# Kernel optimization log

Hardware: AMD Instinct MI355X
Metric: run time of the kernel (lower is better)

Reference implementation:

```python
import jax
import jax.numpy as jnp
from jax import lax
import numpy as np

D_MODEL = 1024
BATCH = 16
SEQ = 2048
DEPTH = 2

N_AB = (DEPTH + 1) // 2
N_CD = DEPTH // 2
D_FF = 4 * D_MODEL
EPS = 1e-5
SHORT_CONV = 3

RW_HEADS = 8
RW_HEAD = 64
RW_DIM = RW_HEADS * RW_HEAD
RW_DECAY_RANK = 64
RW_AAA_RANK = 64
RW_GATE_RANK = 128
RW_COLS = 3 * RW_DIM + RW_DECAY_RANK + RW_AAA_RANK + RW_GATE_RANK
RW_GN_EPS = 64e-5

MB_HEADDIM = 64
MB_HEADS = 16
MB_DIM = MB_HEADS * MB_HEADDIM
MB_GROUPS = 2
MB_HPG = MB_HEADS // MB_GROUPS
MB_STATE = 128
MB_CHUNK = 128
MB_XBC = MB_DIM + 2 * MB_GROUPS * MB_STATE
MB_COLS = MB_DIM + MB_XBC + 2 * MB_HEADS

AB_IN = RW_COLS + MB_COLS
AB_OUT = RW_DIM + MB_DIM

S5_GROUP = 16
S5_GROUPS = 32
S5_DIM = S5_GROUP * S5_GROUPS
S5_STATE = 64

ML_HEADS = 8
ML_HEAD = 128
ML_DIM = ML_HEADS * ML_HEAD
ML_BLOCK = 4
ML_CHUNK = 64
ML_COLS = 2 * ML_DIM + 4 * ML_HEADS

CD_IN = S5_DIM + ML_COLS
CD_OUT = S5_DIM + ML_DIM


def _split(t, sizes):
    return jnp.split(t, np.cumsum(sizes)[:-1].tolist(), axis=-1)


def rmsnorm(x, w):
    xf = x.astype(jnp.float32)
    y = xf * lax.rsqrt(jnp.mean(xf * xf, axis=-1, keepdims=True) + EPS)
    return (y * w.astype(jnp.float32)).astype(x.dtype)


def head_norm(x, w, eps):
    xf = x.astype(jnp.float32)
    xc = xf - jnp.mean(xf, axis=-1, keepdims=True)
    y = xc * lax.rsqrt(jnp.mean(xc * xc, axis=-1, keepdims=True) + eps)
    return y.reshape(x.shape[:-2] + (-1,)) * w.astype(jnp.float32)


def to_dirs(t):
    return jnp.stack([t, jnp.flip(t, axis=1)])


def flip_dir1(t):
    return jnp.stack([t[0], jnp.flip(t[1], axis=1)])


def merge_dirs(t):
    return t.reshape((-1,) + t.shape[2:])


def centred_shift(y, mu):
    prev = jnp.pad(y[:, :-1], ((0, 0), (1, 0), (0, 0)))
    nxt = jnp.pad(y[:, 1:], ((0, 0), (0, 1), (0, 0)))
    return y + mu[0] * (prev - y) + mu[1] * (nxt - y)


def centred_dwconv(x, w, b):
    K, C = w.shape
    out = lax.conv_general_dilated(
        x, w[:, None, :], window_strides=(1,), padding=[((K - 1) // 2, (K - 1) // 2)],
        dimension_numbers=("NWC", "WIO", "NWC"), feature_group_count=C)
    return out + b


def rwkv7_scan(r, w, k, v, a, b):
    n, H, K = r.shape[1], r.shape[2], r.shape[3]

    def step(state, inp):
        r_t, w_t, k_t, v_t, a_t, b_t = inp
        sa = jnp.einsum("nhvk,nhk->nhv", state, a_t)
        state = (state * w_t[:, :, None, :] + sa[..., None] * b_t[:, :, None, :]
                 + v_t[..., None] * k_t[:, :, None, :])
        return state, jnp.einsum("nhvk,nhk->nhv", state, r_t)

    _, y = lax.scan(step, jnp.zeros((n, H, K, K), r.dtype), (r, w, k, v, a, b))
    return y


def rwkv7_mixer(cols, mu, w0, w2, a0, a2, g2, k_k, k_a, r_k, ln_w):
    bsz, seq, _ = cols.shape
    cols = centred_shift(cols, mu).astype(jnp.float32)
    r, k, v, w_lr, a_lr, g_lr = _split(
        cols, [RW_DIM, RW_DIM, RW_DIM, RW_DECAY_RANK, RW_AAA_RANK, RW_GATE_RANK])
    heads = lambda t: t.reshape(t.shape[:-1] + (RW_HEADS, RW_HEAD))
    w_log = -jax.nn.softplus(-(w0[:, None, None, :]
                               + jnp.einsum("bsr,drc->dbsc", jnp.tanh(w_lr), w2))) - 0.5
    decay = jnp.exp(-jnp.exp(w_log))
    a = jax.nn.sigmoid(a0 + a_lr @ a2)
    g = jax.nn.sigmoid(g_lr) @ g2
    kk = heads(k * k_k)
    kk = kk * lax.rsqrt(jnp.maximum(jnp.sum(kk * kk, axis=-1, keepdims=True), 1e-12))
    k = k * (1.0 + (a - 1.0) * k_a)
    r_h, k_h, v_h, a_h = heads(r), heads(k), heads(v), heads(a)
    tm = lambda t: jnp.swapaxes(merge_dirs(t), 0, 1)
    y = rwkv7_scan(tm(to_dirs(r_h)), tm(flip_dir1(heads(decay))), tm(to_dirs(k_h)),
                   tm(to_dirs(v_h)), tm(to_dirs(-kk)), tm(to_dirs(kk * a_h)))
    y = flip_dir1(jnp.swapaxes(y, 0, 1).reshape(2, bsz, seq, RW_HEADS, RW_HEAD)).sum(0)
    y = head_norm(y, ln_w, RW_GN_EPS)
    bonus = (jnp.sum(r_h * k_h * r_k, axis=-1, keepdims=True) * v_h).reshape(bsz, seq, RW_DIM)
    return (y + bonus) * g


def segsum_exp(a):
    T = a.shape[-1]
    cs = jnp.cumsum(a, axis=-1)
    tri = jnp.tril(jnp.ones((T, T), bool))
    return jnp.exp(jnp.where(tri, cs[..., :, None] - cs[..., None, :], -jnp.inf))


def ssd_chunked(xdt, la, bm, cm, chunk):
    n, S, G, E, P = xdt.shape
    N = bm.shape[-1]
    nc = S // chunk
    xdt = xdt.reshape(n, nc, chunk, G, E, P)
    bm = bm.reshape(n, nc, chunk, G, N)
    cm = cm.reshape(n, nc, chunk, G, N)
    la = jnp.moveaxis(la.reshape(n, nc, chunk, G, E), (3, 4), (1, 2))
    a_cs = jnp.cumsum(la, axis=-1)
    scores = jnp.einsum("nclgd,ncsgd->ngcls", cm, bm)
    m = scores[:, :, None] * segsum_exp(la)
    y_diag = jnp.einsum("ngecls,ncsgep->nclgep", m, xdt)
    decay_states = jnp.exp(a_cs[..., -1:] - a_cs)
    states = jnp.einsum("nclgd,ngecl,nclgep->ncgepd", bm, decay_states, xdt)
    states = jnp.concatenate([jnp.zeros_like(states[:, :1]), states], axis=1)
    chunk_decay = segsum_exp(jnp.pad(a_cs[..., -1], ((0, 0), (0, 0), (0, 0), (1, 0))))
    states = jnp.einsum("ngezc,ncgepd->nzgepd", chunk_decay, states)[:, :-1]
    y_off = jnp.einsum("nclgd,ncgepd,ngecl->nclgep", cm, states, jnp.exp(a_cs))
    return (y_diag + y_off).reshape(n, S, G, E, P)


def mamba2_mixer(cols, conv_w, conv_b, dt_bias, A_log, Dskip, norm_w):
    bsz, seq, _ = cols.shape
    f32 = jnp.float32
    z, xbc, dt = _split(cols, [MB_DIM, MB_XBC, 2 * MB_HEADS])
    xbc = jax.nn.silu(centred_dwconv(xbc, conv_w, conv_b))
    xs, bm, cm = _split(xbc, [MB_DIM, MB_GROUPS * MB_STATE, MB_GROUPS * MB_STATE])
    xs = xs.reshape(bsz, seq, MB_GROUPS, MB_HPG, MB_HEADDIM).astype(f32)
    bm = bm.reshape(bsz, seq, MB_GROUPS, MB_STATE).astype(f32)
    cm = cm.reshape(bsz, seq, MB_GROUPS, MB_STATE).astype(f32)
    dt = jax.nn.softplus(dt.reshape(bsz, seq, 2, MB_HEADS).astype(f32) + dt_bias.astype(f32))
    dt = flip_dir1(jnp.moveaxis(dt, 2, 0)).reshape(2, bsz, seq, MB_GROUPS, MB_HPG)
    A = -jnp.exp(A_log.astype(f32)).reshape(2, 1, 1, MB_GROUPS, MB_HPG)
    xdt = to_dirs(xs) * dt[..., None]
    y = ssd_chunked(merge_dirs(xdt), merge_dirs(dt * A), merge_dirs(to_dirs(bm)),
                    merge_dirs(to_dirs(cm)), MB_CHUNK)
    y = flip_dir1(y.reshape((2, bsz) + y.shape[1:])).sum(0)
    y = y + Dskip.reshape(MB_GROUPS, MB_HPG, 1) * xs
    y = (y.reshape(bsz, seq, MB_DIM) * jax.nn.silu(z.astype(f32)))
    y = y.reshape(bsz, seq, MB_GROUPS, MB_DIM // MB_GROUPS)
    y = y * lax.rsqrt(jnp.mean(y * y, axis=-1, keepdims=True) + EPS)
    return y.reshape(bsz, seq, MB_DIM) * norm_w


def _s5_combine(e1, e2):
    a1r, a1i, b1r, b1i = e1
    a2r, a2i, b2r, b2i = e2
    return (a2r * a1r - a2i * a1i, a2r * a1i + a2i * a1r,
            a2r * b1r - a2i * b1i + b2r, a2r * b1i + a2i * b1r + b2i)


def s5_mixer(u, A_re, A_im, log_dt, B_re, B_im, C_re, C_im, Dskip, glu_w, glu_b):
    bsz, seq, _ = u.shape
    f32 = jnp.float32
    uf = u.astype(f32)
    ug = uf.reshape(bsz, seq, S5_GROUPS, S5_GROUP)
    Bre, Bim = B_re.astype(f32), B_im.astype(f32)
    y = Dskip * uf
    for d in range(2):
        dt = jnp.exp(log_dt[d].astype(f32))[:, None]
        ar = jnp.minimum(A_re[d].astype(f32), -1e-4)
        ai = A_im[d].astype(f32)
        mag = jnp.exp(dt * ar)
        abr, abi = mag * jnp.cos(dt * ai), mag * jnp.sin(dt * ai)
        den = ar * ar + ai * ai
        fr = ((abr - 1.0) * ar + abi * ai) / den
        fi = (abi * ar - (abr - 1.0) * ai) / den
        bbr = fr[..., None] * Bre - fi[..., None] * Bim
        bbi = fr[..., None] * Bim + fi[..., None] * Bre
        ud = ug if d == 0 else jnp.flip(ug, axis=1)
        bur = jnp.einsum("bsgm,gpm->bsgp", ud, bbr)
        bui = jnp.einsum("bsgm,gpm->bsgp", ud, bbi)
        a_shape = (1, seq, S5_GROUPS, S5_STATE)
        _, _, xr, xi = lax.associative_scan(
            _s5_combine, (jnp.broadcast_to(abr, a_shape), jnp.broadcast_to(abi, a_shape), bur, bui),
            axis=1)
        yd = (jnp.einsum("bsgp,gmp->bsgm", xr, C_re[d].astype(f32))
              - jnp.einsum("bsgp,gmp->bsgm", xi, C_im[d].astype(f32)))
        if d == 1:
            yd = jnp.flip(yd, axis=1)
        y = y + yd.reshape(bsz, seq, S5_DIM)
    y = jax.nn.gelu(y)
    return y * jax.nn.sigmoid(y @ glu_w + glu_b)


def mlstm_chunkwise(q, k, v, log_i, log_f, chunk):
    n, S, H, dh = q.shape
    nc = S // chunk

    def to_chunks(t):
        t = t.reshape((n, nc, chunk, H) + t.shape[3:])
        return jnp.moveaxis(t, (1, 3), (0, 2))

    tri = jnp.tril(jnp.ones((chunk, chunk), bool))

    def step(carry, inp):
        C, nv, m = carry
        qc, kc, vc, li, lf = inp
        b = jnp.cumsum(lf, axis=-1)
        log_d = jnp.where(tri, b[..., :, None] - b[..., None, :] + li[..., None, :], -jnp.inf)
        inter = b + m[..., None]
        m_t = jnp.maximum(jnp.max(log_d, axis=-1), inter)
# ... rest of the reference not shown
```

## Files before the change

kernel.hip:

```cpp
#include <hip/hip_runtime.h>
#include <hip/hip_cooperative_groups.h>
#include <stdint.h>
#include <cstdio>
namespace cg = cooperative_groups;

typedef unsigned short bf16_t;
typedef short bf16x8 __attribute__((ext_vector_type(8)));
typedef float f32x4 __attribute__((ext_vector_type(4)));
typedef unsigned u32x4 __attribute__((ext_vector_type(4)));
typedef unsigned u32x2 __attribute__((ext_vector_type(2)));

#define DI __device__ __forceinline__
#define LANEID() ((int)__builtin_amdgcn_mbcnt_hi(~0u, __builtin_amdgcn_mbcnt_lo(~0u, 0u)))
#define TIDX (c.wid * 64 + LANEID())
#define MFMA16(a, b, c) __builtin_amdgcn_mfma_f32_16x16x32_bf16((a), (b), (c), 0, 0, 0)

constexpr int NTOK = 32768, SEQ = 2048;
constexpr size_t MiB = 1ull << 20;
constexpr size_t OFF_WABIN = 0;
constexpr size_t OFF_WABOUT = OFF_WABIN + 4480ull * 1024 * 2;
constexpr size_t OFF_W1 = OFF_WABOUT + 1024ull * 1536 * 2;
constexpr size_t OFF_W2 = OFF_W1 + 2ull * 4096 * 1024 * 2;
constexpr size_t OFF_WCDIN = OFF_W2 + 2ull * 4096 * 1024 * 2;
constexpr size_t OFF_WCDOUT = OFF_WCDIN + 2688ull * 1024 * 2;
// ... 351 lines not shown
  DI float* Wl() const { return P() + 192; }
  DI float* Mt() const { return P() + 256; }
  DI float* gl() const { return P() + 320; }
  f32x4 acc[NVB][2];
  int lane, w, fr, fq;
  DI void init(char* smem, int tid_) {
    sm = smem;
    lane = tid_ & 63; w = tid_ >> 6; fr = lane & 15; fq = lane >> 4;
    for (int i = tid_; i < DV * QP / 2; i += 256) ((unsigned*)St())[i] = 0u;
#pragma unroll
    for (int vb = 0; vb < NVB; ++vb) { acc[vb][0] = (f32x4){0.f, 0.f, 0.f, 0.f}; acc[vb][1] = (f32x4){0.f, 0.f, 0.f, 0.f}; }
  }
  DI bf16x8 gather(const bf16_t* base, int pitch, int r0, int col) const { bf16x8 r;
#pragma unroll
    for (int jj = 0; jj < 8; ++jj) r[jj] = (short)base[(r0 + jj) * pitch + col];
    return r; }
  DI void compute_y(f32x4 (&y)[NVB]) {
    bf16x8 qa[4];
#pragma unroll
    for (int ks = 0; ks < 4; ++ks) qa[ks] = *(const bf16x8*)(Qs() + (w * 16 + fr) * QP + ks * 32 + fq * 8);
#pragma unroll
    for (int nb = 0; nb < 4; ++nb) {
      f32x4 g = (f32x4){0.f, 0.f, 0.f, 0.f};
      if (nb <= w) {
#pragma unroll
        for (int ks = 0; ks < 4; ++ks) { const bf16x8 kb = *(const bf16x8*)(Ks() + (nb * 16 + fr) * QP + ks * 32 + fq * 8); g = MFMA16(qa[ks], kb, g); }
      }
      const int s = nb * 16 + fr; const float qs = Qv()[s];
#pragma unroll
      for (int j = 0; j < 4; ++j) { const int t = w * 16 + fq * 4 + j; const float m = (s <= t) ? g[j] * __expf(P()[t] - qs) : 0.f; Ms()[t * MP + s] = f2bf(m); }
    }
    __syncthreads();
#pragma unroll
    for (int vb = 0; vb < NVB; ++vb) y[vb] = (f32x4){0.f, 0.f, 0.f, 0.f};
#pragma unroll
    for (int ks = 0; ks < 4; ++ks)
      {
#pragma unroll
        for (int vb = 0; vb < NVB; ++vb) { const bf16x8 sb = *(const bf16x8*)(St() + (vb * 16 + fr) * QP + ks * 32 + fq * 8); y[vb] = MFMA16(qa[ks], sb, y[vb]); } __builtin_amdgcn_sched_barrier(0); }
    float sc[4];
#pragma unroll
    for (int j = 0; j < 4; ++j) sc[j] = __expf(I()[w * 16 + fq * 4 + j]);
#pragma unroll
    for (int vb = 0; vb < NVB; ++vb)
#pragma unroll
      for (int j = 0; j < 4; ++j) y[vb][j] *= sc[j];
#pragma unroll
    for (int k2 = 0; k2 < 2; ++k2) {
      if (k2 * 32 <= w * 16 + 15) {
        const bf16x8 ma = *(const bf16x8*)(Ms() + (w * 16 + fr) * MP + k2 * 32 + fq * 8);
#pragma unroll
        for (int vb = 0; vb < NVB; ++vb) { const bf16x8 vf = gather(Vs(), VP, k2 * 32 + fq * 8, vb * 16 + fr); y[vb] = MFMA16(ma, vf, y[vb]); __builtin_amdgcn_sched_barrier(0); }
      }
    }
  }
  DI void update() {
    __syncthreads();
    const float g = __expf(gl()[0]);
#pragma unroll
    for (int vb = 0; vb < NVB; ++vb) { acc[vb][0] *= g; acc[vb][1] *= g; }
#pragma unroll
    for (int k2 = 0; k2 < 2; ++k2) {
      const int s0 = k2 * 32 + fq * 8;
      float wsc[8];
#pragma unroll
      for (int jj = 0; jj < 8; ++jj) wsc[jj] = __expf(Wl()[s0 + jj]);
      const bf16x8 kb0 = gather(Ks(), QP, s0, (2 * w) * 16 + fr), kb1 = gather(Ks(), QP, s0, (2 * w + 1) * 16 + fr);
#pragma unroll
      for (int vb = 0; vb < NVB; ++vb) {
        bf16x8 va;
#pragma unroll
        for (int jj = 0; jj < 8; ++jj) va[jj] = (short)f2bf(bf2f(Vs()[(s0 + jj) * VP + vb * 16 + fr]) * wsc[jj]);
        acc[vb][0] = MFMA16(va, kb0, acc[vb][0]); acc[vb][1] = MFMA16(va, kb1, acc[vb][1]);
        __builtin_amdgcn_sched_barrier(0);
      }
    }
#pragma unroll
    for (int vb = 0; vb < NVB; ++vb)
#pragma unroll
      for (int nn = 0; nn < 2; ++nn)
#pragma unroll
        for (int j = 0; j < 4; ++j) St()[(vb * 16 + fq * 4 + j) * QP + (2 * w + nn) * 16 + fr] = f2bf(acc[vb][nn][j]);
    __syncthreads();
  }
};

DI void mamba_item(const Ctx& c, int item, char* smem) {
  const Params& p = c.p; (void)p;
  const int dir = item >> 8, b = (item >> 4) & 15, head = item & 15, gq = head >> 3;
  const int tid = TIDX;
  Gla<64> G; G.init(smem, tid);
  const bf16_t* raw = (const bf16_t*)(p.ws + OFF_R2);
  const bf16_t* BC = (const bf16_t*)(p.ws + OFF_XN + 32 * MiB);
  bf16_t* Y = (bf16_t*)p.out + (size_t)dir * NTOK * 1024;
  const float Aneg = -expf(p.mb_A_log[dir * 16 + head]), dtb = p.mb_dt_bias[dir * 16 + head];
  const int cvi = tid & 7, tg = tid >> 3, xc = head * 64 + cvi * 8;
  u32x4 px[4]; bf16_t pdt[2] = {0, 0}; bf16_t pdts = 0;
#define MB_LOADBC(c_) do { \
    _Pragma("unroll") for (int i = 0; i < 8; ++i) { const int v_ = tid + i * 256, s_ = v_ >> 5, cv_ = v_ & 31, st_ = (c_) * 64 + s_, t_ = dir ? (SEQ - 1 - st_) : st_; \
      pbc[i] = ld8(BC + ((size_t)b * SEQ + t_) * 512 + (cv_ < 16 ? 256 + gq * 128 + cv_ * 8 : gq * 128 + (cv_ - 16) * 8)); } } while (0)
#define MB_PREFETCH(c_) do { \
    { const int tb_ = dir ? (SEQ - 1 - ((c_) * 64 + tg * 2 + 1)) : ((c_) * 64 + tg * 2); \
      _Pragma("unroll") for (int j = 0; j < 4; ++j) { const int t_ = tb_ - 1 + j; px[j] = (t_ >= 0 && t_ < SEQ) ? ld8(raw + ((size_t)b * SEQ + t_) * 2592 + 1024 + xc) : (u32x4){0u, 0u, 0u, 0u}; } \
      pdt[0] = raw[((size_t)b * SEQ + tb_) * 2592 + 2560 + dir * 16 + head]; pdt[1] = raw[((size_t)b * SEQ + tb_ + 1) * 2592 + 2560 + dir * 16 + head]; } \
    if (tid < 64) { const int st_ = (c_) * 64 + tid, t_ = dir ? (SEQ - 1 - st_) : st_; pdts = raw[((size_t)b * SEQ + t_) * 2592 + 2560 + dir * 16 + head]; } } while (0)
  MB_PREFETCH(0);
  for (int c = 0; c < SEQ / 64; ++c) {
    u32x4 pbc[8];
    MB_LOADBC(c);
    { asm volatile("" ::: "memory");
      float cw0[8], cw1[8], cw2[8], cbv[8];
#pragma unroll
      for (int j = 0; j < 8; ++j) { cw0[j] = p.mb_conv_w[xc + j]; cw1[j] = p.mb_conv_w[1536 + xc + j]; cw2[j] = p.mb_conv_w[3072 + xc + j]; cbv[j] = p.mb_conv_b[xc + j]; }
      float R[4][8];
#pragma unroll
      for (int j = 0; j < 4; ++j) unpack8(px[j], R[j]);
#pragma unroll
      for (int i = 0; i < 2; ++i) {
        const int pi = dir ? (1 - i) : i;
        const float dt = softplusf_(bf2f(pdt[dir ? (1 - i) : i]) + dtb);
        float o[8];
#pragma unroll
        for (int j = 0; j < 8; ++j) o[j] = dt * siluf_(cbv[j] + cw0[j] * R[pi][j] + cw1[j] * R[pi + 1][j] + cw2[j] * R[pi + 2][j]);
        *(u32x4*)(G.Vs() + (tg * 2 + i) * G.VP + cvi * 8) = pack8(o);
      } }
    if (tid < 64) {
      const int s = tid;
      const float dt = softplusf_(bf2f(pdts) + dtb);
      const float cs = wave_incl_sum(dt * Aneg, s); const float csl = __shfl(cs, 63);
      G.P()[s] = cs; G.Qv()[s] = cs; G.I()[s] = cs; G.Wl()[s] = csl - cs; if (s == 0) G.gl()[0] = csl;
    }
#pragma unroll
    for (int i = 0; i < 8; ++i) { const int v = tid + i * 256, s = v >> 5, cv = v & 31; *(u32x4*)((cv < 16 ? G.Qs() : G.Ks()) + s * G.QP + (cv & 15) * 8) = pbc[i]; }
    if (c + 1 < SEQ / 64) MB_PREFETCH(c + 1);
    __syncthreads();
    f32x4 y[4];
    G.compute_y(y);
#pragma unroll
    for (int vb = 0; vb < 4; ++vb)
#pragma unroll
      for (int j = 0; j < 4; ++j) { const int s = G.w * 16 + G.fq * 4 + j, st = c * 64 + s, t = dir ? (SEQ - 1 - st) : st; Y[((size_t)b * SEQ + t) * 1024 + head * 64 + vb * 16 + G.fr] = f2bf(y[vb][j]); }
    G.update();
  }
#undef MB_PREFETCH
#undef MB_LOADBC
}

DI void mlstm_item(const Ctx& c, int item, char* smem) {
  const Params& p = c.p; (void)p;
  const int half = item & 1, head = (item >> 1) & 7, b = (item >> 4) & 15, dir = item >> 8;
  const int tid = TIDX;
  Gla<80> G; G.init(smem, tid);
  float* Wl_ = (float*)(smem + Gla<80>::BYTES);
  for (int i = tid; i < 128; i += 256) { const int ch = head * 128 + i; Wl_[i] = p.ml_conv_w[ch]; Wl_[128 + i] = p.ml_conv_w[1024 + ch]; Wl_[256 + i] = p.ml_conv_w[2048 + ch]; Wl_[384 + i] = p.ml_conv_b[ch]; }
  for (int i = tid; i < 512; i += 256) { Wl_[512 + i] = p.ml_wq[head * 512 + i]; Wl_[1024 + i] = p.ml_wk[head * 512 + i] * 0.08838834764831845f; Wl_[1536 + i] = p.ml_wv[head * 512 + i]; }
  if (tid < 64) { for (int j = 0; j < 16; ++j) G.Vs()[tid * G.VP + 64 + j] = (j == 0) ? (bf16_t)0x3f80 : (bf16_t)0; }
  const bf16_t* raw = (const bf16_t*)(p.ws + OFF_MLRAW);
  bf16_t* H = (bf16_t*)(p.ws + OFF_HFB) + (size_t)dir * NTOK * 1024;
  const float ib = p.ml_i_b[dir * 8 + head], fb = p.ml_f_b[dir * 8 + head];
  const int cvi = tid & 15, tg = tid >> 4, ch = head * 128 + cvi * 8;
  float mprev = 0.f;
  u32x4 px[6]; bf16_t pgi = 0, pgf = 0;
#define ML_PREFETCH(c_) do { const int tb_ = dir ? (SEQ - 1 - ((c_) * 64 + tg * 4 + 3)) : ((c_) * 64 + tg * 4); \
    _Pragma("unroll") for (int j = 0; j < 6; ++j) { const int t_ = tb_ - 1 + j; px[j] = (t_ >= 0 && t_ < SEQ) ? ld8(raw + ((size_t)b * SEQ + t_) * 2080 + ch) : (u32x4){0u, 0u, 0u, 0u}; } \
    if (tid < 64) { const int st_ = (c_) * 64 + tid, t_ = dir ? (SEQ - 1 - st_) : st_; const size_t tok_ = (size_t)b * SEQ + t_; pgi = raw[tok_ * 2080 + 2048 + dir * 8 + head]; pgf = raw[tok_ * 2080 + 2064 + dir * 8 + head]; } } while (0)
  ML_PREFETCH(0);
  __syncthreads();
  for (int c = 0; c < SEQ / 64; ++c) {
    {
#pragma unroll
      for (int i = 0; i < 4; ++i) {
        float prv[8], cur[8], nxt[8];
        { const u32x4 a = dir ? px[3 - i] : px[i], bq = dir ? px[4 - i] : px[i + 1], cq = dir ? px[5 - i] : px[i + 2]; unpack8(a, prv); unpack8(bq, cur); unpack8(cq, nxt); }
        float xcv[8], q[8], k[8], v[8];
#pragma unroll
        for (int j4 = 0; j4 < 2; ++j4) {
          const f32x4 w0 = *(const f32x4*)(Wl_ + cvi * 8 + j4 * 4), w1 = *(const f32x4*)(Wl_ + 128 + cvi * 8 + j4 * 4), w2 = *(const f32x4*)(Wl_ + 256 + cvi * 8 + j4 * 4), bb = *(const f32x4*)(Wl_ + 384 + cvi * 8 + j4 * 4);
#pragma unroll
          for (int j = 0; j < 4; ++j) xcv[j4 * 4 + j] = siluf_(bb[j] + w0[j] * prv[j4 * 4 + j] + w1[j] * cur[j4 * 4 + j] + w2[j] * nxt[j4 * 4 + j]);
        }
#pragma unroll
        for (int bl = 0; bl < 2; ++bl) {
          f32x4 aq = (f32x4){0.f, 0.f, 0.f, 0.f}, ak = aq, av = aq;
#pragma unroll
          for (int cc = 0; cc < 4; ++cc) {
            const int wi = (cvi * 2 + bl) * 16 + cc * 4;
            aq += *(const f32x4*)(Wl_ + 512 + wi) * xcv[bl * 4 + cc]; ak += *(const f32x4*)(Wl_ + 1024 + wi) * xcv[bl * 4 + cc]; av += *(const f32x4*)(Wl_ + 1536 + wi) * cur[bl * 4 + cc];
          }
#pragma unroll
          for (int d = 0; d < 4; ++d) { q[bl * 4 + d] = aq[d]; k[bl * 4 + d] = ak[d]; v[bl * 4 + d] = av[d]; }
        }
        const int s = tg * 4 + i;
        *(u32x4*)(G.Qs() + s * G.QP + cvi * 8) = pack8(q);
        *(u32x4*)(G.Ks() + s * G.QP + cvi * 8) = pack8(k);
        if ((cvi >> 3) == half) *(u32x4*)(G.Vs() + s * G.VP + (cvi & 7) * 8) = pack8(v);
        __builtin_amdgcn_sched_barrier(0);
      } }
    if (tid < 64) {
      const int s = tid;
      const float li = bf2f(pgi) + ib;
      const float fx = bf2f(pgf) + fb;
      const float lf = fminf(fx, 0.f) - __logf(1.0f + __expf(-fabsf(fx)));
      const float bc = wave_incl_sum(lf, s);
      const float cc = li - bc;
      const float pm = fmaxf(wave_incl_max(cc, s), mprev);
      const float pml = __shfl(pm, 63), bl = __shfl(bc, 63);
      G.P()[s] = -pm; G.Qv()[s] = -cc; G.I()[s] = mprev - pm; G.Wl()[s] = cc - pml; G.Mt()[s] = bc + pm; if (s == 0) G.gl()[0] = mprev - pml;
      mprev = bl + pml;
    }
    if (c + 1 < SEQ / 64) ML_PREFETCH(c + 1);
    __syncthreads();
    f32x4 y[5];
    G.compute_y(y);
#pragma unroll
    for (int j = 0; j < 4; ++j) {
      const float den = __shfl(y[4][j], G.lane & 48);
      const int s = G.w * 16 + G.fq * 4 + j, st = c * 64 + s, t = dir ? (SEQ - 1 - st) : st;
      const float dn = 1.0f / fmaxf(fabsf(den), __expf(-G.Mt()[s]));
#pragma unroll
      for (int vb = 0; vb < 4; ++vb) H[((size_t)b * SEQ + t) * 1024 + head * 128 + half * 64 + vb * 16 + G.fr] = f2bf(y[vb][j] * dn);
    }
    G.update();
  }
#undef ML_PREFETCH
}

DI void s5_item(const Ctx& c, int item, char* smem) {
  const Params& p = c.p; (void)p;
  constexpr int T = 32, XP = 136;
  const int dir = item >> 7, b = (item >> 3) & 15, gq = item & 7;
  const int tid = TIDX, lane = tid & 63, wave = tid >> 6, fr = lane & 15, fq = lane >> 4;
  const int g = gq * 4 + wave;
  float* Uw = (float*)smem + wave * (T * 16);
  bf16_t* Xw = (bf16_t*)(smem + 4 * T * 16 * 4) + wave * (T * XP);
  const bf16_t* U = (const bf16_t*)(p.ws + OFF_S5U);
  bf16_t* Y = (bf16_t*)(p.ws + OFF_S5Y) + (size_t)dir * NTOK * 512;
  const float dtv = expf(p.s5_log_dt[dir * 32 + g]);
  const float ar = fminf(p.s5_A_re[(dir * 32 + g) * 64 + lane], -1e-4f), ai = p.s5_A_im[(dir * 32 + g) * 64 + lane];
  const float mag = expf(dtv * ar), abr = mag * cosf(dtv * ai), abi = mag * sinf(dtv * ai);
  const float den = ar * ar + ai * ai;
  const float f_r = ((abr - 1.0f) * ar + abi * ai) / den, f_i = (abi * ar - (abr - 1.0f) * ai) / den;
  float bbr[16], bbi[16];
#pragma unroll
  for (int m = 0; m < 16; ++m) { const float br = p.s5_B_re[(g * 64 + lane) * 16 + m], bi = p.s5_B_im[(g * 64 + lane) * 16 + m]; bbr[m] = f_r * br - f_i * bi; bbi[m] = f_r * bi + f_i * br; }
  bf16x8 cf[4];
#pragma unroll
  for (int ks = 0; ks < 4; ++ks)
#pragma unroll
    for (int jj = 0; jj < 8; ++jj) { const int k = ks * 32 + fq * 8 + jj; const size_t base = ((size_t)(dir * 32 + g) * 16 + fr) * 64;
      cf[ks][jj] = (short)f2bf(k < 64 ? p.s5_C_re[base + k] : -p.s5_C_im[base + k - 64]); }
  float xr = 0.f, xi = 0.f;
  u32x4 pu;
#define S5_PREFETCH(c0_) do { const int s_ = lane >> 1, st_ = (c0_) + s_, t_ = dir ? (SEQ - 1 - st_) : st_; pu = ld8(U + ((size_t)b * SEQ + t_) * 512 + g * 16 + (lane & 1) * 8); } while (0)
  S5_PREFETCH(0);
  for (int c0 = 0; c0 < SEQ; c0 += T) {
    __syncthreads();
    { float uf[8]; unpack8(pu, uf); float* d = Uw + (lane >> 1) * 16 + (lane & 1) * 8; *(f32x4*)d = (f32x4){uf[0], uf[1], uf[2], uf[3]}; *(f32x4*)(d + 4) = (f32x4){uf[4], uf[5], uf[6], uf[7]}; }
    __syncthreads();
    if (c0 + T < SEQ) S5_PREFETCH(c0 + T);
#pragma unroll 4
    for (int s = 0; s < T; ++s) {
      float bur = 0.f, bui = 0.f;
#pragma unroll
      for (int m4 = 0; m4 < 4; ++m4) { const f32x4 uv = *(const f32x4*)(Uw + s * 16 + m4 * 4);
#pragma unroll
        for (int j = 0; j < 4; ++j) { bur += bbr[m4 * 4 + j] * uv[j]; bui += bbi[m4 * 4 + j] * uv[j]; } }
      const float nr = abr * xr - abi * xi + bur, ni = abr * xi + abi * xr + bui;
      xr = nr; xi = ni;
      Xw[s * XP + lane] = f2bf(xr); Xw[s * XP + 64 + lane] = f2bf(xi);
    }
    __syncthreads();
#pragma unroll
    for (int mb = 0; mb < 2; ++mb) {
      f32x4 y = (f32x4){0.f, 0.f, 0.f, 0.f};
#pragma unroll
      for (int ks = 0; ks < 4; ++ks) { const bf16x8 xa = *(const bf16x8*)(Xw + (mb * 16 + fr) * XP + ks * 32 + fq * 8); y = MFMA16(xa, cf[ks], y); }
#pragma unroll
      for (int j = 0; j < 4; ++j) { const int s = mb * 16 + fq * 4 + j, st = c0 + s, t = dir ? (SEQ - 1 - st) : st; Y[((size_t)b * SEQ + t) * 512 + g * 16 + fr] = f2bf(y[j]); }
    }
  }
#undef S5_PREFETCH
}

DI void phase_post0(const Ctx& c) {
  const Params& p = c.p; (void)p;
  const int lane = TIDX & 63, wid = TIDX >> 6;
  const int gw = blockIdx.x * 4 + wid, nw = gridDim.x * 4;
  {
    bf16_t* E0 = (bf16_t*)(p.ws + OFF_R1); const bf16_t* E1 = E0 + (size_t)NTOK * 512; const bf16_t* Ab = E1 + (size_t)NTOK * 512;
    const bf16_t* G = (const bf16_t*)(p.ws + OFF_XN); const bf16_t* RKV = (const bf16_t*)(p.ws + OFF_RKV);
    for (int u = gw; u < NTOK * 8; u += nw) {
      const int tok = u >> 3, h = u & 7, c = h * 64 + lane;
      const float y = bf2f(E0[(size_t)tok * 512 + c]) + bf2f(E1[(size_t)tok * 512 + c]);
      const float mean = wave_sum(y) * (1.0f / 64.0f); const float d = y - mean; const float var = wave_sum(d * d) * (1.0f / 64.0f);
      const float yn = d * rsqrtf(var + 64e-5f) * p.rw_ln_w[c];
      const float r = bf2f(RKV[(size_t)tok * 1536 + c]), k = bf2f(RKV[(size_t)tok * 1536 + 512 + c]), v = bf2f(RKV[(size_t)tok * 1536 + 1024 + c]);
      const float a = bf2f(Ab[(size_t)tok * 512 + c]);
      const float k2 = k * (1.0f + (a - 1.0f) * p.rw_k_a[c]);
      const float bonus = wave_sum(r * k2 * p.rw_r_k[c]) * v;
      E0[(size_t)tok * 512 + c] = f2bf((yn + bonus) * bf2f(G[(size_t)tok * 512 + c]));
    }
  }
  {
    bf16_t* raw = (bf16_t*)(p.ws + OFF_R2);
    const bf16_t* Y0 = (const bf16_t*)p.out; const bf16_t* Y1 = Y0 + (size_t)NTOK * 1024;
    const float* cw = p.mb_conv_w; const float* cb = p.mb_conv_b;
    for (int u = gw; u < NTOK * 2; u += nw) {
      const int tok = u >> 1, gq = u & 1, col = gq * 512 + lane * 8, head = col >> 6, t = tok & (SEQ - 1);
      float y0[8], y1[8], z[8], cur[8], prv[8], nxt[8], o[8];
      unpack8(ld8(Y0 + (size_t)tok * 1024 + col), y0); unpack8(ld8(Y1 + (size_t)tok * 1024 + col), y1);
      bf16_t* zp = raw + (size_t)tok * 2592 + col;
      unpack8(ld8(zp), z);
      const bf16_t* rp = zp + 1024;
      unpack8(ld8(rp), cur);
      if (t > 0) unpack8(ld8(rp - 2592), prv); else for (int j = 0; j < 8; ++j) prv[j] = 0.f;
      if (t < SEQ - 1) unpack8(ld8(rp + 2592), nxt); else for (int j = 0; j < 8; ++j) nxt[j] = 0.f;
      const float D = p.mb_D[head];
      float ss = 0.f;
#pragma unroll
      for (int j = 0; j < 8; ++j) { const float xs = siluf_(cb[col + j] + cw[col + j] * prv[j] + cw[1536 + col + j] * cur[j] + cw[3072 + col + j] * nxt[j]);
        const float yy = (y0[j] + y1[j] + D * xs) * siluf_(z[j]); o[j] = yy; ss += yy * yy; }
      ss = wave_sum(ss);
      const float rs = rsqrtf(ss * (1.0f / 512.0f) + 1e-5f);
#pragma unroll
      for (int j = 0; j < 8; ++j) o[j] = o[j] * rs * p.mb_norm_w[col + j];
      *(u32x4*)zp = pack8(o);
    }
  }
}

DI float gelu_tanh(float x) { const float u = 0.7978845608028654f * (x + 0.044715f * x * x * x); return 0.5f * x * (1.0f + tanhf(u)); }

DI void phase_post1(const Ctx& c) {
  const Params& p = c.p; (void)p;
  const int lane = TIDX & 63, wid = TIDX >> 6;
  const int gw = blockIdx.x * 4 + wid, nw = gridDim.x * 4;
  {
    const bf16_t* U = (const bf16_t*)(p.ws + OFF_S5U); const bf16_t* Y0 = (const bf16_t*)(p.ws + OFF_S5Y); const bf16_t* Y1 = Y0 + (size_t)NTOK * 512;
    bf16_t* YG = (bf16_t*)(p.ws + OFF_YG);
    for (int tok = gw; tok < NTOK; tok += nw) {
      const int col = lane * 8; float u[8], a[8], c[8], o[8];
      unpack8(ld8(U + (size_t)tok * 512 + col), u); unpack8(ld8(Y0 + (size_t)tok * 512 + col), a); unpack8(ld8(Y1 + (size_t)tok * 512 + col), c);
#pragma unroll
      for (int j = 0; j < 8; ++j) o[j] = gelu_tanh(p.s5_D[col + j] * u[j] + a[j] + c[j]);
      *(u32x4*)(YG + (size_t)tok * 512 + col) = pack8(o);
    }
  }
  {
    bf16_t* raw = (bf16_t*)(p.ws + OFF_MLRAW);
    const bf16_t* HF = (const bf16_t*)(p.ws + OFF_HFB); const bf16_t* HB = HF + (size_t)NTOK * 1024;
    for (int u = gw; u < NTOK * 8; u += nw) {
      const int tok = u >> 3, head = u & 7, c = head * 128 + lane * 2, t = tok & (SEQ - 1);
      const unsigned hf = *(const unsigned*)(HF + (size_t)tok * 1024 + c), hb = *(const unsigned*)(HB + (size_t)tok * 1024 + c);
      const float h0 = __uint_as_float(hf << 16) + __uint_as_float(hb << 16), h1 = __uint_as_float(hf & 0xffff0000u) + __uint_as_float(hb & 0xffff0000u);
      const float mean = wave_sum(h0 + h1) * (1.0f / 128.0f);
      const float d0 = h0 - mean, d1 = h1 - mean;
      const float var = wave_sum(d0 * d0 + d1 * d1) * (1.0f / 128.0f);
      const float rs = rsqrtf(var + 1e-5f);
      bf16_t* xp = raw + (size_t)tok * 2080 + c;
      const unsigned xc_ = *(const unsigned*)xp;
      const unsigned xp_ = t > 0 ? *(const unsigned*)(xp - 2080) : 0u, xn_ = t < SEQ - 1 ? *(const unsigned*)(xp + 2080) : 0u;
      const unsigned ov = *(const unsigned*)(xp + 1024);
      float o[2];
#pragma unroll
      for (int j = 0; j < 2; ++j) {
        const float cur = j ? __uint_as_float(xc_ & 0xffff0000u) : __uint_as_float(xc_ << 16);
        const float prv = j ? __uint_as_float(xp_ & 0xffff0000u) : __uint_as_float(xp_ << 16);
        const float nxt = j ? __uint_as_float(xn_ & 0xffff0000u) : __uint_as_float(xn_ << 16);
        const float og = j ? __uint_as_float(ov & 0xffff0000u) : __uint_as_float(ov << 16);
        const float xcv = siluf_(p.ml_conv_b[c + j] + p.ml_conv_w[c + j] * prv + p.ml_conv_w[1024 + c + j] * cur + p.ml_conv_w[2048 + c + j] * nxt);
        const float hn = (j ? d1 : d0) * rs * p.ml_norm_w[c + j];
        o[j] = sigmoidf_(og) * hn + p.ml_skip[c + j] * xcv;
      }
      *(unsigned*)(xp + 1024) = pack2(o[0], o[1]);
    }
  }
}

DI void phase_final(const Ctx& c) {
  const Params& p = c.p; (void)p;
  const int lane = TIDX & 63, wid = TIDX >> 6;
  for (int u = blockIdx.x; u < NTOK / 4; u += gridDim.x) {
    float* xr = p.out + (size_t)(u * 4 + wid) * 1024;
    f32x4 v[4]; float ss = 0.f;
#pragma unroll
    for (int i = 0; i < 4; ++i) { v[i] = *(const f32x4*)(xr + i * 256 + lane * 4); ss += v[i][0] * v[i][0] + v[i][1] * v[i][1] + v[i][2] * v[i][2] + v[i][3] * v[i][3]; }
    ss = wave_sum(ss);
    const float rs = rsqrtf(ss * (1.0f / 1024.0f) + 1e-5f);
#pragma unroll
    for (int i = 0; i < 4; ++i) { const f32x4 g = *(const f32x4*)(p.norm_final + i * 256 + lane * 4); *(f32x4*)(xr + i * 256 + lane * 4) = v[i] * rs * g; }
  }
}

constexpr int NPHASE = 20;
#ifdef NO_RW
#define RWK(x)
#else
#define RWK(x) x
#endif
#ifdef NO_MB
#define MBK(x)
#else
#define MBK(x) x
#endif
#ifndef ONLY_PHASE
#define ONLY_PHASE -1
#endif
#define PH(k) case k: if (ONLY_PHASE >= 0 && ONLY_PHASE != k) break;
template <int ph> DI void run_phase(const Ctx& c, char* smem) {
  const Params& p = c.p; (void)p;
  char* ws = p.ws;
  bf16_t* XN = (bf16_t*)(ws + OFF_XN);
  switch (ph) {
    PH(0) phase_prep(c, smem); break;
    PH(1) gemm_phase(smem, XN, 1024, 1 << 30, XN, 1024, (const bf16_t*)(ws + OFF_WABIN), 1024, 35,
                       EpiSplit{(bf16_t*)(ws + OFF_R1), 1792, 1792, (bf16_t*)(ws + OFF_R2), 2592, 2592}, TIDX); break;
    PH(2) phase_rw_shift(c); break;
    PH(3) phase_rw_small_gemms(c, smem); break;
    PH(4) {
      const int G = gridDim.x, bx = blockIdx.x;
      if (G >= 512) { if (bx < 256) { RWK(rwkv_item(c, bx, smem);) } else for (int u = bx - 256; u < 512; u += G - 256) { MBK(mamba_item(c, u, smem);) } }
      else { for (int u = bx; u < 256; u += G) { RWK(rwkv_item(c, u, smem);) } __syncthreads(); for (int u = bx + ((256 - bx + G - 1) / G) * G; u < 768; u += G) { MBK(mamba_item(c, u - 256, smem);) } }
    } break;
    PH(5) phase_post0(c); break;
    PH(6) gemm_phase(smem, (const bf16_t*)(ws + OFF_R1), 512, 512, (const bf16_t*)(ws + OFF_R2), 2592, (const bf16_t*)(ws + OFF_WABOUT), 1536, 8, EpiResid{p.x, p.out}, TIDX); break;
    PH(7) phase_rmsnorm(c, p.out, p.norm_mlp); break;
    PH(8) gemm_phase(smem, XN, 1024, 1 << 30, XN, 1024, (const bf16_t*)(ws + OFF_W1), 1024, 32, EpiRelu2{(bf16_t*)(ws + OFF_R1)}, TIDX); break;
    PH(9) gemm_phase(smem, (const bf16_t*)(ws + OFF_R1), 4096, 1 << 30, XN, 1024, (const bf16_t*)(ws + OFF_W2), 4096, 8, EpiResid{p.out, p.out}, TIDX); break;
    PH(10) phase_rmsnorm(c, p.out, p.norm_mix + 1024); break;
    PH(11) gemm_phase(smem, XN, 1024, 1 << 30, XN, 1024, (const bf16_t*)(ws + OFF_WCDIN), 1024, 21,
                        EpiSplit{(bf16_t*)(ws + OFF_S5U), 512, 512, (bf16_t*)(ws + OFF_MLRAW), 2080, 2080}, TIDX); break;
    PH(12) {
      const int G = gridDim.x, bx = blockIdx.x;
      for (int u = bx; u < 512; u += G) mlstm_item(c, u, smem);
      __syncthreads();
      { int u0 = bx + ((512 - bx + G - 1) / G) * G; for (int u = u0; u < 768; u += G) s5_item(c, u - 512, smem); }
    } break;
    PH(13) phase_post1(c); break;
    PH(14) gemm_phase(smem, (const bf16_t*)(ws + OFF_YG), 512, 1 << 30, XN, 1024, (const bf16_t*)(ws + OFF_WGLU), 512, 4,
                        EpiGlu{(const bf16_t*)(ws + OFF_YG), p.s5_glu_b, (bf16_t*)(ws + OFF_S5Y)}, TIDX); break;
    PH(15) gemm_phase(smem, (const bf16_t*)(ws + OFF_S5Y), 512, 512, (const bf16_t*)(ws + OFF_MLRAW) + 1024, 2080, (const bf16_t*)(ws + OFF_WCDOUT), 1536, 8, EpiResid{p.out, p.out}, TIDX); break;
    PH(16) phase_rmsnorm(c, p.out, p.norm_mlp + 1024); break;
    PH(17) gemm_phase(smem, XN, 1024, 1 << 30, XN, 1024, (const bf16_t*)(ws + OFF_W1) + 4096ull * 1024, 1024, 32, EpiRelu2{(bf16_t*)(ws + OFF_R1)}, TIDX); break;
    PH(18) gemm_phase(smem, (const bf16_t*)(ws + OFF_R1), 4096, 1 << 30, XN, 1024, (const bf16_t*)(ws + OFF_W2) + 4096ull * 1024, 4096, 8, EpiResid{p.out, p.out}, TIDX); break;
    PH(19) phase_final(c); break;
    default: break;
  }
}

DI void grid_barrier(const Ctx& c, unsigned idx) {
  const Params& p = c.p; (void)p;
  asm volatile("s_waitcnt vmcnt(0)" ::: "memory");
  __syncthreads();
  if (TIDX == 0) {
    unsigned* cnt = (unsigned*)(p.ws + OFF_BAR);
    __builtin_amdgcn_fence(__ATOMIC_RELEASE, "agent");
    asm volatile("s_waitcnt vmcnt(0)" ::: "memory");
    __hip_atomic_fetch_add(cnt, 1u, __ATOMIC_RELAXED, __HIP_MEMORY_SCOPE_AGENT);
    const unsigned target = idx * gridDim.x;
    while (__hip_atomic_load(cnt, __ATOMIC_RELAXED, __HIP_MEMORY_SCOPE_AGENT) < target) __builtin_amdgcn_s_sleep(1);
    __builtin_amdgcn_fence(__ATOMIC_ACQUIRE, "agent");
    asm volatile("s_waitcnt vmcnt(0)" ::: "memory");
  }
  __syncthreads();
}
template <int PHI> DI void run_from(const Ctx& c, char* smem, int ph0, int ph1) {
  const Params& p = c.p; (void)p;
  if constexpr (PHI < NPHASE) {
    if (ph0 <= PHI && PHI < ph1) {
      run_phase<PHI>(c, smem);
      if (PHI + 1 < ph1) {
        if constexpr (PHI == 0) { __syncthreads(); cg::this_grid().sync(); }
        else grid_barrier(c, (unsigned)PHI);
      }
    }
    run_from<PHI + 1>(c, smem, ph0, ph1);
  }
}

__global__ void __launch_bounds__(256, 2) mega(Params p, int ph0, int ph1) {
  extern __shared__ __attribute__((aligned(16))) char smem[];
  const Ctx c{p, __builtin_amdgcn_readfirstlane((int)(__builtin_amdgcn_workitem_id_x() >> 6))};
  run_from<0>(c, smem, ph0, ph1);
}

#ifndef ONE_LAUNCH
#define ONE_LAUNCH 1
#endif

extern "C" void kernel_launch(void* const* d_in, const int* in_sizes, int n_in, void* d_out, int out_size, void* d_ws, size_t ws_size,
                              hipStream_t stream) {
  static int grid_blocks = 0;
  if (!grid_blocks) {
    hipFuncSetAttribute((const void*)mega, hipFuncAttributeMaxDynamicSharedMemorySize, LDS_BYTES);
    int dev = 0, cus = 0, per_cu = 0;
    hipGetDevice(&dev);
    hipDeviceGetAttribute(&cus, hipDeviceAttributeMultiprocessorCount, dev);
    hipOccupancyMaxActiveBlocksPerMultiprocessor(&per_cu, mega, 256, LDS_BYTES);
    if (per_cu > 2) per_cu = 2;
    if (per_cu < 1) per_cu = 1;
    grid_blocks = cus * per_cu;
  }
  Params p{};
  const float** pf = (const float**)&p;
  for (int i = 0; i < 45; ++i) pf[i] = (const float*)d_in[i];
  p.out = (float*)d_out;
  p.ws = (char*)d_ws;
#if ONE_LAUNCH
  int ph0 = 0, ph1 = NPHASE;
  void* args[] = {&p, &ph0, &ph1};
  hipError_t e = hipLaunchCooperativeKernel((const void*)mega, dim3(grid_blocks), dim3(256), args, LDS_BYTES, stream);
  if (e != hipSuccess) fprintf(stderr, "cooperative launch failed: %s (grid %d)\n", hipGetErrorString(e), grid_blocks);
#else
  for (int ph = 0; ph < NPHASE; ++ph) hipLaunchKernelGGL(mega, dim3(grid_blocks), dim3(256), LDS_BYTES, stream, p, ph, ph + 1);
#endif
}
```

Before: 6.156 ms.

## Use MFMA for S5 input projection, vectorize post phases, pad mLSTM weights

The S5 scan now computes the B·u input contribution with MFMA per 16-step chunk instead of scalar FMAs, and drops the block-level syncs around the shared U buffer. The RWKV and mLSTM post-processing loops switch from one wave per head with wave reductions to 8-wide vector loads with in-lane and DPP reductions. The mLSTM shared-memory weights get padded strides to avoid bank conflicts. Phase 12 reorders work when the grid is large so S5 items run on otherwise idle blocks before the mLSTM items. In exchange, B is rounded to bf16 for the MFMA path, and the S5 kernel uses more shared memory per wave.

```diff
diff --git a/kernel.hip b/kernel.hip
--- a/kernel.hip
+++ b/kernel.hip
@@ -527,8 +527,8 @@
   const int tid = TIDX;
   Gla<80> G; G.init(smem, tid);
   float* Wl_ = (float*)(smem + Gla<80>::BYTES);
-  for (int i = tid; i < 128; i += 256) { const int ch = head * 128 + i; Wl_[i] = p.ml_conv_w[ch]; Wl_[128 + i] = p.ml_conv_w[1024 + ch]; Wl_[256 + i] = p.ml_conv_w[2048 + ch]; Wl_[384 + i] = p.ml_conv_b[ch]; }
-  for (int i = tid; i < 512; i += 256) { Wl_[512 + i] = p.ml_wq[head * 512 + i]; Wl_[1024 + i] = p.ml_wk[head * 512 + i] * 0.08838834764831845f; Wl_[1536 + i] = p.ml_wv[head * 512 + i]; }
+  for (int i = tid; i < 128; i += 256) { const int ch = head * 128 + i, li = (i >> 3) * 12 + (i & 7); Wl_[li] = p.ml_conv_w[ch]; Wl_[192 + li] = p.ml_conv_w[1024 + ch]; Wl_[384 + li] = p.ml_conv_w[2048 + ch]; Wl_[576 + li] = p.ml_conv_b[ch]; }
+  for (int i = tid; i < 512; i += 256) { const int li = (i >> 5) * 36 + (i & 31); Wl_[768 + li] = p.ml_wq[head * 512 + i]; Wl_[768 + 576 + li] = p.ml_wk[head * 512 + i] * 0.08838834764831845f; Wl_[768 + 1152 + li] = p.ml_wv[head * 512 + i]; }
   if (tid < 64) { for (int j = 0; j < 16; ++j) G.Vs()[tid * G.VP + 64 + j] = (j == 0) ? (bf16_t)0x3f80 : (bf16_t)0; }
   const bf16_t* raw = (const bf16_t*)(p.ws + OFF_MLRAW);
   bf16_t* H = (bf16_t*)(p.ws + OFF_HFB) + (size_t)dir * NTOK * 1024;
@@ -550,7 +550,7 @@
         float xcv[8], q[8], k[8], v[8];
 #pragma unroll
         for (int j4 = 0; j4 < 2; ++j4) {
-          const f32x4 w0 = *(const f32x4*)(Wl_ + cvi * 8 + j4 * 4), w1 = *(const f32x4*)(Wl_ + 128 + cvi * 8 + j4 * 4), w2 = *(const f32x4*)(Wl_ + 256 + cvi * 8 + j4 * 4), bb = *(const f32x4*)(Wl_ + 384 + cvi * 8 + j4 * 4);
+          const f32x4 w0 = *(const f32x4*)(Wl_ + cvi * 12 + j4 * 4), w1 = *(const f32x4*)(Wl_ + 192 + cvi * 12 + j4 * 4), w2 = *(const f32x4*)(Wl_ + 384 + cvi * 12 + j4 * 4), bb = *(const f32x4*)(Wl_ + 576 + cvi * 12 + j4 * 4);
 #pragma unroll
           for (int j = 0; j < 4; ++j) xcv[j4 * 4 + j] = siluf_(bb[j] + w0[j] * prv[j4 * 4 + j] + w1[j] * cur[j4 * 4 + j] + w2[j] * nxt[j4 * 4 + j]);
         }
@@ -559,8 +559,8 @@
           f32x4 aq = (f32x4){0.f, 0.f, 0.f, 0.f}, ak = aq, av = aq;
 #pragma unroll
           for (int cc = 0; cc < 4; ++cc) {
-            const int wi = (cvi * 2 + bl) * 16 + cc * 4;
-            aq += *(const f32x4*)(Wl_ + 512 + wi) * xcv[bl * 4 + cc]; ak += *(const f32x4*)(Wl_ + 1024 + wi) * xcv[bl * 4 + cc]; av += *(const f32x4*)(Wl_ + 1536 + wi) * cur[bl * 4 + cc];
+            const int wi = cvi * 36 + bl * 16 + cc * 4;
+            aq += *(const f32x4*)(Wl_ + 768 + wi) * xcv[bl * 4 + cc]; ak += *(const f32x4*)(Wl_ + 768 + 576 + wi) * xcv[bl * 4 + cc]; av += *(const f32x4*)(Wl_ + 768 + 1152 + wi) * cur[bl * 4 + cc];
           }
 #pragma unroll
           for (int d = 0; d < 4; ++d) { q[bl * 4 + d] = aq[d]; k[bl * 4 + d] = ak[d]; v[bl * 4 + d] = av[d]; }
@@ -602,57 +602,72 @@
 
 DI void s5_item(const Ctx& c, int item, char* smem) {
   const Params& p = c.p; (void)p;
-  constexpr int T = 32, XP = 136;
+  constexpr int T = 16, XP = 136, BP = 132;
   const int dir = item >> 7, b = (item >> 3) & 15, gq = item & 7;
   const int tid = TIDX, lane = tid & 63, wave = tid >> 6, fr = lane & 15, fq = lane >> 4;
   const int g = gq * 4 + wave;
-  float* Uw = (float*)smem + wave * (T * 16);
-  bf16_t* Xw = (bf16_t*)(smem + 4 * T * 16 * 4) + wave * (T * XP);
+  float* BUw = (float*)smem + wave * (T * BP);
+  bf16_t* Xw = (bf16_t*)(smem + 4 * T * BP * 4) + wave * (T * XP);
   const bf16_t* U = (const bf16_t*)(p.ws + OFF_S5U);
   bf16_t* Y = (bf16_t*)(p.ws + OFF_S5Y) + (size_t)dir * NTOK * 512;
   const float dtv = expf(p.s5_log_dt[dir * 32 + g]);
-  const float ar = fminf(p.s5_A_re[(dir * 32 + g) * 64 + lane], -1e-4f), ai = p.s5_A_im[(dir * 32 + g) * 64 + lane];
-  const float mag = expf(dtv * ar), abr = mag * cosf(dtv * ai), abi = mag * sinf(dtv * ai);
-  const float den = ar * ar + ai * ai;
-  const float f_r = ((abr - 1.0f) * ar + abi * ai) / den, f_i = (abi * ar - (abr - 1.0f) * ai) / den;
-  float bbr[16], bbi[16];
-#pragma unroll
-  for (int m = 0; m < 16; ++m) { const float br = p.s5_B_re[(g * 64 + lane) * 16 + m], bi = p.s5_B_im[(g * 64 + lane) * 16 + m]; bbr[m] = f_r * br - f_i * bi; bbi[m] = f_r * bi + f_i * br; }
+  float abr, abi;
+  { const float ar = fminf(p.s5_A_re[(dir * 32 + g) * 64 + lane], -1e-4f), ai = p.s5_A_im[(dir * 32 + g) * 64 + lane];
+    const float mag = expf(dtv * ar); abr = mag * cosf(dtv * ai); abi = mag * sinf(dtv * ai); }
+  bf16x8 bf_[8];
+#pragma unroll
+  for (int q = 0; q < 4; ++q) {
+    const int pp = q * 16 + fr;
+    const float ar = fminf(p.s5_A_re[(dir * 32 + g) * 64 + pp], -1e-4f), ai = p.s5_A_im[(dir * 32 + g) * 64 + pp];
+    const float mag = expf(dtv * ar), br_ = mag * cosf(dtv * ai), bi_ = mag * sinf(dtv * ai), den = ar * ar + ai * ai;
+    const float f_r = ((br_ - 1.0f) * ar + bi_ * ai) / den, f_i = (bi_ * ar - (br_ - 1.0f) * ai) / den;
+    float vr[8], vi[8];
+#pragma unroll
+    for (int jj = 0; jj < 8; ++jj) {
+      float bre = 0.f, bim = 0.f;
+      if (fq < 2) { bre = p.s5_B_re[(g * 64 + pp) * 16 + fq * 8 + jj]; bim = p.s5_B_im[(g * 64 + pp) * 16 + fq * 8 + jj]; }
+      vr[jj] = f_r * bre - f_i * bim; vi[jj] = f_r * bim + f_i * bre;
+    }
+    bf_[q] = __builtin_bit_cast(bf16x8, pack8(vr)); bf_[4 + q] = __builtin_bit_cast(bf16x8, pack8(vi));
+  }
   bf16x8 cf[4];
 #pragma unroll
-  for (int ks = 0; ks < 4; ++ks)
-#pragma unroll
-    for (int jj = 0; jj < 8; ++jj) { const int k = ks * 32 + fq * 8 + jj; const size_t base = ((size_t)(dir * 32 + g) * 16 + fr) * 64;
-      cf[ks][jj] = (short)f2bf(k < 64 ? p.s5_C_re[base + k] : -p.s5_C_im[base + k - 64]); }
+  for (int ks = 0; ks < 4; ++ks) {
+    float cv[8];
+#pragma unroll
+    for (int jj = 0; jj < 8; ++jj) { const int k = ks * 32 + fq * 8 + jj; const size_t base = ((size_t)(dir * 32 + g) * 16 + fr) * 64; cv[jj] = k < 64 ? p.s5_C_re[base + k] : -p.s5_C_im[base + k - 64]; }
+    cf[ks] = __builtin_bit_cast(bf16x8, pack8(cv));
+  }
   float xr = 0.f, xi = 0.f;
   u32x4 pu;
-#define S5_PREFETCH(c0_) do { const int s_ = lane >> 1, st_ = (c0_) + s_, t_ = dir ? (SEQ - 1 - st_) : st_; pu = ld8(U + ((size_t)b * SEQ + t_) * 512 + g * 16 + (lane & 1) * 8); } while (0)
+#define S5_PREFETCH(c0_) do { const int st_ = (c0_) + fr, t_ = dir ? (SEQ - 1 - st_) : st_; \
+    pu = (fq < 2) ? ld8(U + ((size_t)b * SEQ + t_) * 512 + g * 16 + fq * 8) : (u32x4){0u, 0u, 0u, 0u}; } while (0)
   S5_PREFETCH(0);
   for (int c0 = 0; c0 < SEQ; c0 += T) {
-    __syncthreads();
-    { float uf[8]; unpack8(pu, uf); float* d = Uw + (lane >> 1) * 16 + (lane & 1) * 8; *(f32x4*)d = (f32x4){uf[0], uf[1], uf[2], uf[3]}; *(f32x4*)(d + 4) = (f32x4){uf[4], uf[5], uf[6], uf[7]}; }
-    __syncthreads();
+    const bf16x8 ua = __builtin_bit_cast(bf16x8, pu);
     if (c0 + T < SEQ) S5_PREFETCH(c0 + T);
-#pragma unroll 4
+    asm volatile("" ::: "memory");
+#pragma unroll
+    for (int nb = 0; nb < 8; ++nb) {
+      f32x4 bu = MFMA16(ua, bf_[nb], ((f32x4){0.f, 0.f, 0.f, 0.f}));
+#pragma unroll
+      for (int j = 0; j < 4; ++j) BUw[(fq * 4 + j) * BP + nb * 16 + fr] = bu[j];
+    }
+    asm volatile("" ::: "memory");
+#pragma unroll
     for (int s = 0; s < T; ++s) {
-      float bur = 0.f, bui = 0.f;
-#pragma unroll
-      for (int m4 = 0; m4 < 4; ++m4) { const f32x4 uv = *(const f32x4*)(Uw + s * 16 + m4 * 4);
-#pragma unroll
-        for (int j = 0; j < 4; ++j) { bur += bbr[m4 * 4 + j] * uv[j]; bui += bbi[m4 * 4 + j] * uv[j]; } }
+      const float bur = BUw[s * BP + lane], bui = BUw[s * BP + 64 + lane];
       const float nr = abr * xr - abi * xi + bur, ni = abr * xi + abi * xr + bui;
       xr = nr; xi = ni;
-      Xw[s * XP + lane] = f2bf(xr); Xw[s * XP + 64 + lane] = f2bf(xi);
-    }
-    __syncthreads();
-#pragma unroll
-    for (int mb = 0; mb < 2; ++mb) {
-      f32x4 y = (f32x4){0.f, 0.f, 0.f, 0.f};
-#pragma unroll
-      for (int ks = 0; ks < 4; ++ks) { const bf16x8 xa = *(const bf16x8*)(Xw + (mb * 16 + fr) * XP + ks * 32 + fq * 8); y = MFMA16(xa, cf[ks], y); }
-#pragma unroll
-      for (int j = 0; j < 4; ++j) { const int s = mb * 16 + fq * 4 + j, st = c0 + s, t = dir ? (SEQ - 1 - st) : st; Y[((size_t)b * SEQ + t) * 512 + g * 16 + fr] = f2bf(y[j]); }
-    }
+      const unsigned pk = pack2(xr, xi);
+      Xw[s * XP + lane] = (bf16_t)(pk & 0xffffu); Xw[s * XP + 64 + lane] = (bf16_t)(pk >> 16);
+    }
+    asm volatile("" ::: "memory");
+    f32x4 y = (f32x4){0.f, 0.f, 0.f, 0.f};
+#pragma unroll
+    for (int ks = 0; ks < 4; ++ks) { const bf16x8 xa = *(const bf16x8*)(Xw + fr * XP + ks * 32 + fq * 8); y = MFMA16(xa, cf[ks], y); }
+#pragma unroll
+    for (int j = 0; j < 4; ++j) { const int st = c0 + fq * 4 + j, t = dir ? (SEQ - 1 - st) : st; Y[((size_t)b * SEQ + t) * 512 + g * 16 + fr] = f2bf(y[j]); }
   }
 #undef S5_PREFETCH
 }
@@ -664,16 +679,23 @@
   {
     bf16_t* E0 = (bf16_t*)(p.ws + OFF_R1); const bf16_t* E1 = E0 + (size_t)NTOK * 512; const bf16_t* Ab = E1 + (size_t)NTOK * 512;
     const bf16_t* G = (const bf16_t*)(p.ws + OFF_XN); const bf16_t* RKV = (const bf16_t*)(p.ws + OFF_RKV);
-    for (int u = gw; u < NTOK * 8; u += nw) {
-      const int tok = u >> 3, h = u & 7, c = h * 64 + lane;
-      const float y = bf2f(E0[(size_t)tok * 512 + c]) + bf2f(E1[(size_t)tok * 512 + c]);
-      const float mean = wave_sum(y) * (1.0f / 64.0f); const float d = y - mean; const float var = wave_sum(d * d) * (1.0f / 64.0f);
-      const float yn = d * rsqrtf(var + 64e-5f) * p.rw_ln_w[c];
-      const float r = bf2f(RKV[(size_t)tok * 1536 + c]), k = bf2f(RKV[(size_t)tok * 1536 + 512 + c]), v = bf2f(RKV[(size_t)tok * 1536 + 1024 + c]);
-      const float a = bf2f(Ab[(size_t)tok * 512 + c]);
-      const float k2 = k * (1.0f + (a - 1.0f) * p.rw_k_a[c]);
-      const float bonus = wave_sum(r * k2 * p.rw_r_k[c]) * v;
-      E0[(size_t)tok * 512 + c] = f2bf((yn + bonus) * bf2f(G[(size_t)tok * 512 + c]));
+    for (int tok = gw; tok < NTOK; tok += nw) {
+      const int c = lane * 8;
+      float y0[8], y1[8], r[8], k[8], v[8], a[8], g[8], o[8];
+      unpack8(ld8(E0 + (size_t)tok * 512 + c), y0); unpack8(ld8(E1 + (size_t)tok * 512 + c), y1);
+      unpack8(ld8(RKV + (size_t)tok * 1536 + c), r); unpack8(ld8(RKV + (size_t)tok * 1536 + 512 + c), k); unpack8(ld8(RKV + (size_t)tok * 1536 + 1024 + c), v);
+      unpack8(ld8(Ab + (size_t)tok * 512 + c), a); unpack8(ld8(G + (size_t)tok * 512 + c), g);
+      float sy = 0.f, sb = 0.f;
+#pragma unroll
+      for (int j = 0; j < 8; ++j) { y0[j] += y1[j]; sy += y0[j]; const float k2 = k[j] * (1.0f + (a[j] - 1.0f) * p.rw_k_a[c + j]); sb += r[j] * k2 * p.rw_r_k[c + j]; }
+      const float mean = sum8(sy) * (1.0f / 64.0f); sb = sum8(sb);
+      float sv = 0.f;
+#pragma unroll
+      for (int j = 0; j < 8; ++j) { y0[j] -= mean; sv += y0[j] * y0[j]; }
+      const float rs = rsqrtf(sum8(sv) * (1.0f / 64.0f) + 64e-5f);
+#pragma unroll
+      for (int j = 0; j < 8; ++j) o[j] = (y0[j] * rs * p.rw_ln_w[c + j] + sb * v[j]) * g[j];
+      *(u32x4*)(E0 + (size_t)tok * 512 + c) = pack8(o);
     }
   }
   {
@@ -724,30 +746,31 @@
   {
     bf16_t* raw = (bf16_t*)(p.ws + OFF_MLRAW);
     const bf16_t* HF = (const bf16_t*)(p.ws + OFF_HFB); const bf16_t* HB = HF + (size_t)NTOK * 1024;
-    for (int u = gw; u < NTOK * 8; u += nw) {
-      const int tok = u >> 3, head = u & 7, c = head * 128 + lane * 2, t = tok & (SEQ - 1);
-      const unsigned hf = *(const unsigned*)(HF + (size_t)tok * 1024 + c), hb = *(const unsigned*)(HB + (size_t)tok * 1024 + c);
-      const float h0 = __uint_as_float(hf << 16) + __uint_as_float(hb << 16), h1 = __uint_as_float(hf & 0xffff0000u) + __uint_as_float(hb & 0xffff0000u);
-      const float mean = wave_sum(h0 + h1) * (1.0f / 128.0f);
-      const float d0 = h0 - mean, d1 = h1 - mean;
-      const float var = wave_sum(d0 * d0 + d1 * d1) * (1.0f / 128.0f);
-      const float rs = rsqrtf(var + 1e-5f);
+    for (int u = gw; u < NTOK * 2; u += nw) {
+      const int tok = u >> 1, c = (u & 1) * 512 + lane * 8, t = tok & (SEQ - 1);
+      float hf[8], hb[8], cur[8], prv[8], nxt[8], og[8], o[8];
+      unpack8(ld8(HF + (size_t)tok * 1024 + c), hf); unpack8(ld8(HB + (size_t)tok * 1024 + c), hb);
       bf16_t* xp = raw + (size_t)tok * 2080 + c;
-      const unsigned xc_ = *(const unsigned*)xp;
-      const unsigned xp_ = t > 0 ? *(const unsigned*)(xp - 2080) : 0u, xn_ = t < SEQ - 1 ? *(const unsigned*)(xp + 2080) : 0u;
-      const unsigned ov = *(const unsigned*)(xp + 1024);
-      float o[2];
-#pragma unroll
-      for (int j = 0; j < 2; ++j) {
-        const float cur = j ? __uint_as_float(xc_ & 0xffff0000u) : __uint_as_float(xc_ << 16);
-        const float prv = j ? __uint_as_float(xp_ & 0xffff0000u) : __uint_as_float(xp_ << 16);
-        const float nxt = j ? __uint_as_float(xn_ & 0xffff0000u) : __uint_as_float(xn_ << 16);
-        const float og = j ? __uint_as_float(ov & 0xffff0000u) : __uint_as_float(ov << 16);
-        const float xcv = siluf_(p.ml_conv_b[c + j] + p.ml_conv_w[c + j] * prv + p.ml_conv_w[1024 + c + j] * cur + p.ml_conv_w[2048 + c + j] * nxt);
-        const float hn = (j ? d1 : d0) * rs * p.ml_norm_w[c + j];
-        o[j] = sigmoidf_(og) * hn + p.ml_skip[c + j] * xcv;
+      unpack8(ld8(xp), cur);
+      if (t > 0) unpack8(ld8(xp - 2080), prv); else for (int j = 0; j < 8; ++j) prv[j] = 0.f;
+      if (t < SEQ - 1) unpack8(ld8(xp + 2080), nxt); else for (int j = 0; j < 8; ++j) nxt[j] = 0.f;
+      unpack8(ld8(xp + 1024), og);
+      float sh = 0.f;
+#pragma unroll
+      for (int j = 0; j < 8; ++j) { hf[j] += hb[j]; sh += hf[j]; }
+      sh = sum8(sh); sh += dpp_mov<0x140>(sh);
+      const float mean = sh * (1.0f / 128.0f);
+      float sv = 0.f;
+#pragma unroll
+      for (int j = 0; j < 8; ++j) { hf[j] -= mean; sv += hf[j] * hf[j]; }
+      sv = sum8(sv); sv += dpp_mov<0x140>(sv);
+      const float rs = rsqrtf(sv * (1.0f / 128.0f) + 1e-5f);
+#pragma unroll
+      for (int j = 0; j < 8; ++j) {
+        const float xcv = siluf_(p.ml_conv_b[c + j] + p.ml_conv_w[c + j] * prv[j] + p.ml_conv_w[1024 + c + j] * cur[j] + p.ml_conv_w[2048 + c + j] * nxt[j]);
+        o[j] = sigmoidf_(og[j]) * (hf[j] * rs * p.ml_norm_w[c + j]) + p.ml_skip[c + j] * xcv;
       }
-      *(unsigned*)(xp + 1024) = pack2(o[0], o[1]);
+      *(u32x4*)(xp + 1024) = pack8(o);
     }
   }
 }
@@ -807,9 +830,10 @@
                         EpiSplit{(bf16_t*)(ws + OFF_S5U), 512, 512, (bf16_t*)(ws + OFF_MLRAW), 2080, 2080}, TIDX); break;
     PH(12) {
       const int G = gridDim.x, bx = blockIdx.x;
-      for (int u = bx; u < 512; u += G) mlstm_item(c, u, smem);
-      __syncthreads();
-      { int u0 = bx + ((512 - bx + G - 1) / G) * G; for (int u = u0; u < 768; u += G) s5_item(c, u - 512, smem); }
+      if (G >= 512) { if (bx >= 256 && bx < 512) s5_item(c, bx - 256, smem); __syncthreads(); for (int u = bx; u < 512; u += G) mlstm_item(c, u, smem); }
+      else { for (int u = bx; u < 512; u += G) mlstm_item(c, u, smem);
+        __syncthreads();
+        { int u0 = bx + ((512 - bx + G - 1) / G) * G; for (int u = u0; u < 768; u += G) s5_item(c, u - 512, smem); } }
     } break;
     PH(13) phase_post1(c); break;
     PH(14) gemm_phase(smem, (const bf16_t*)(ws + OFF_YG), 512, 1 << 30, XN, 1024, (const bf16_t*)(ws + OFF_WGLU), 512, 4,
```

Result: faster. 5.653 ms (-8.2%).
